# Optimization experiments

Hardware: AMD Instinct MI355X
Metric: run time of the kernel (lower is better)

Reference implementation:

```python
import jax
import jax.numpy as jnp
from jax import lax
import numpy as np

D_MODEL = 1024
BATCH = 8
SEQ = 2048
DEPTH = 1
DEC_BATCH = 128
DEC_SEQ = 8

PLE_DIM = 256
D_CONV = D_MODEL // 2
CONV_WIDTH = 31
N_DN_HEADS = 4
DN_HEAD_DIM = 128
D_DN = N_DN_HEADS * DN_HEAD_DIM
SHORT_CONV = 4
CHUNK = 64
D_MIX = D_CONV + D_DN
D_IN = 3 * D_CONV + 4 * D_DN + 2 * N_DN_HEADS
EPS = 1e-6


def rms_norm(x, g):
    xf = x.astype(jnp.float32)
    y = xf * lax.rsqrt(jnp.mean(xf * xf, axis=-1, keepdims=True) + EPS)
    return (y * g.astype(jnp.float32)).astype(x.dtype)


def layer_norm(x, g, b):
    xf = x.astype(jnp.float32)
    xc = xf - jnp.mean(xf, axis=-1, keepdims=True)
    y = xc * lax.rsqrt(jnp.mean(xc * xc, axis=-1, keepdims=True) + EPS)
    return (y * g.astype(jnp.float32) + b.astype(jnp.float32)).astype(x.dtype)


def l2_normalize(x):
    xf = x.astype(jnp.float32)
    return xf * lax.rsqrt(jnp.sum(xf * xf, axis=-1, keepdims=True) + EPS)


def causal_depthwise_conv(x, buf, w):
    width, ch = w.shape
    xc = jnp.concatenate([buf.astype(x.dtype), x], axis=1)
    y = lax.conv_general_dilated(xc, w[:, None, :].astype(x.dtype), window_strides=(1,),
                                 padding='VALID', dimension_numbers=('NWC', 'WIO', 'NWC'),
                                 feature_group_count=ch)
    return y, xc[:, xc.shape[1] - (width - 1):]


def gated_delta_rule(q, k, v, g, beta, s0):
    bsz, seqlen, nh, dk = q.shape
    dv = v.shape[-1]
    c = min(CHUNK, seqlen)
    n = -(-seqlen // c)
    pad = n * c - seqlen

    def blocks(t):
        t = t.astype(jnp.float32)
        t = jnp.pad(t, [(0, 0), (0, pad)] + [(0, 0)] * (t.ndim - 2))
        t = t.reshape((bsz, n, c) + t.shape[2:])
        return jnp.moveaxis(t, 3, 1)

    qb, kb, vb, gb, bb = blocks(q), blocks(k), blocks(v), blocks(g), blocks(beta)
    gc = jnp.cumsum(gb, axis=-1)
    incl = jnp.tril(jnp.ones((c, c), dtype=bool))
    strict = jnp.tril(jnp.ones((c, c), dtype=bool), -1)
    diff = gc[..., :, None] - gc[..., None, :]
    decay = jnp.where(incl, jnp.exp(jnp.where(incl, diff, 0.0)), 0.0)
    k_beta = kb * bb[..., None]
    a_mat = jnp.where(strict, jnp.einsum('bhnid,bhnjd->bhnij', k_beta, kb) * decay, 0.0)
    eye = jnp.broadcast_to(jnp.eye(c, dtype=jnp.float32), a_mat.shape)
    rhs = jnp.concatenate([vb * bb[..., None], k_beta * jnp.exp(gc)[..., None]], axis=-1)
    sol = lax.linalg.triangular_solve(eye + a_mat, rhs, left_side=True, lower=True,
                                      unit_diagonal=True)
    u, w = sol[..., :dv], sol[..., dv:]
    qk = jnp.einsum('bhnid,bhnjd->bhnij', qb, kb) * decay
    q_dec = qb * jnp.exp(gc)[..., None]
    k_dec = kb * jnp.exp(gc[..., -1:] - gc)[..., None]
    g_last = jnp.exp(gc[..., -1])

    def step(s, inp):
        qd, kd, uc, wc, qkc, gl = inp
        v_new = uc - jnp.einsum('bhik,bhkv->bhiv', wc, s)
        o = jnp.einsum('bhik,bhkv->bhiv', qd, s) + jnp.einsum('bhij,bhjv->bhiv', qkc, v_new)
        s = s * gl[..., None, None] + jnp.einsum('bhik,bhiv->bhkv', kd, v_new)
        return s, o

    xs = (jnp.moveaxis(q_dec, 2, 0), jnp.moveaxis(k_dec, 2, 0), jnp.moveaxis(u, 2, 0),
          jnp.moveaxis(w, 2, 0), jnp.moveaxis(qk, 2, 0), jnp.moveaxis(g_last, 2, 0))
    s_final, o = lax.scan(step, s0.astype(jnp.float32), xs)
    o = jnp.moveaxis(o, 0, 2)
    o = jnp.moveaxis(o, 1, 3).reshape(bsz, n * c, nh, dv)[:, :seqlen]
    return o, s_final


def hybrid_layer(x, p_emb, conv_buf, dn_buf, s0, norm_mix_g, w_in, conv_dw_w, conv_dw_b,
                 conv_ln_g, conv_ln_b, conv_pw_w, dn_conv_w, dn_a_log, dn_dt_bias, dn_norm_g,
                 w_out, ple_norm_g, ple_gate_w, ple_proj_w):
    bsz, seqlen, _ = x.shape
    h = rms_norm(x, norm_mix_g)
    proj = h @ w_in
    cuts = [int(i) for i in np.cumsum([D_CONV, D_CONV, D_CONV, 3 * D_DN, D_DN, N_DN_HEADS])]
    glu_a, glu_b, c_gate, qkv, z, b_raw, a_raw = jnp.split(proj, cuts, axis=-1)

    u = glu_a * jax.nn.sigmoid(glu_b)
    c, new_conv_buf = causal_depthwise_conv(u, conv_buf, conv_dw_w)
    c = jax.nn.silu(layer_norm(c + conv_dw_b, conv_ln_g, conv_ln_b))
    c = (c @ conv_pw_w) * jax.nn.silu(c_gate)

    qkv_c, new_dn_buf = causal_depthwise_conv(qkv, dn_buf, dn_conv_w)
    qkv_c = jax.nn.silu(qkv_c)
    q, k, v = jnp.split(qkv_c, 3, axis=-1)
    heads = (bsz, seqlen, N_DN_HEADS, DN_HEAD_DIM)
    q = l2_normalize(q.reshape(heads)) * (DN_HEAD_DIM ** -0.5)
    k = l2_normalize(k.reshape(heads))
    v = v.reshape(heads)
    beta = jax.nn.sigmoid(b_raw.astype(jnp.float32))
    g = -jnp.exp(dn_a_log.astype(jnp.float32)) * jax.nn.softplus(
        a_raw.astype(jnp.float32) + dn_dt_bias.astype(jnp.float32))
    o, s_new = gated_delta_rule(q, k, v, g, beta, s0)
    o = rms_norm(o.astype(x.dtype), dn_norm_g) * jax.nn.silu(z.reshape(heads))

    mix = jnp.concatenate([c, o.reshape(bsz, seqlen, D_DN)], axis=-1) @ w_out
    x = x + mix

    gate = jax.nn.sigmoid(rms_norm(x, ple_norm_g) @ ple_gate_w)
    x = x + gate * (p_emb.astype(x.dtype) @ ple_proj_w)
    return x, new_conv_buf, new_dn_buf, s_new


def setup_inputs(seed: int = 0) -> dict:
    key = jax.random.key(seed)
    ks = jax.random.split(key, 24)
    nrm = lambda k, shape, s: jax.random.normal(k, shape, jnp.float32) * s
    dt = jnp.exp(jax.random.uniform(ks[13], (DEPTH, N_DN_HEADS), jnp.float32,
                                    np.log(1e-3), np.log(1e-1)))
    return {
        'x_prompt': nrm(ks[0], (BATCH, SEQ, D_MODEL), 1.0),
        'x_sample': nrm(ks[1], (DEC_BATCH, DEC_SEQ, D_MODEL), 1.0),
        'state_conv': nrm(ks[2], (DEPTH, DEC_BATCH, CONV_WIDTH - 1, D_CONV), 0.5),
        'state_dn_conv': nrm(ks[3], (DEPTH, DEC_BATCH, SHORT_CONV - 1, 3 * D_DN), 1.0),
        'state_dn_S': nrm(ks[4], (DEPTH, DEC_BATCH, N_DN_HEADS, DN_HEAD_DIM, DN_HEAD_DIM), 0.1),
        'p_prompt': nrm(ks[5], (DEPTH, BATCH, SEQ, PLE_DIM), 1.0),
        'p_sample': nrm(ks[6], (DEPTH, DEC_BATCH, DEC_SEQ, PLE_DIM), 1.0),
        'norm_mix_g': 1.0 + nrm(ks[7], (DEPTH, D_MODEL), 0.02),
        'w_in': nrm(ks[8], (DEPTH, D_MODEL, D_IN), D_MODEL ** -0.5),
        'conv_dw_w': nrm(ks[9], (DEPTH, CONV_WIDTH, D_CONV), CONV_WIDTH ** -0.5),
        'conv_dw_b': nrm(ks[10], (DEPTH, D_CONV), 0.02),
        'conv_ln_g': 1.0 + nrm(ks[11], (DEPTH, D_CONV), 0.02),
        'conv_ln_b': nrm(ks[12], (DEPTH, D_CONV), 0.02),
        'conv_pw_w': nrm(ks[14], (DEPTH, D_CONV, D_CONV), D_CONV ** -0.5),
        'dn_conv_w': nrm(ks[15], (DEPTH, SHORT_CONV, 3 * D_DN), SHORT_CONV ** -0.5),
        'dn_a_log': jnp.log(jax.random.uniform(ks[16], (DEPTH, N_DN_HEADS), jnp.float32, 1.0, 16.0)),
        'dn_dt_bias': dt + jnp.log(-jnp.expm1(-dt)),
        'dn_norm_g': 1.0 + nrm(ks[17], (DEPTH, DN_HEAD_DIM), 0.02),
        'w_out': nrm(ks[18], (DEPTH, D_MIX, D_MODEL), D_MIX ** -0.5),
        'ple_norm_g': 1.0 + nrm(ks[19], (DEPTH, D_MODEL), 0.02),
        'ple_gate_w': nrm(ks[20], (DEPTH, D_MODEL, D_MODEL), D_MODEL ** -0.5),
        'ple_proj_w': nrm(ks[21], (DEPTH, PLE_DIM, D_MODEL), PLE_DIM ** -0.5),
        'final_norm_g': 1.0 + nrm(ks[22], (D_MODEL,), 0.02),
    }


def reference(x_prompt, x_sample, state_conv, state_dn_conv, state_dn_S, p_prompt, p_sample,
              norm_mix_g, w_in, conv_dw_w, conv_dw_b, conv_ln_g, conv_ln_b, conv_pw_w,
              dn_conv_w, dn_a_log, dn_dt_bias, dn_norm_g, w_out, ple_norm_g, ple_gate_w,
              ple_proj_w, final_norm_g):
    xp, xs = x_prompt, x_sample
    bp = x_prompt.shape[0]
    cp, dp, sp, cs, ds, ss = [], [], [], [], [], []
    for i in range(DEPTH):
        lw = (norm_mix_g[i], w_in[i], conv_dw_w[i], conv_dw_b[i], conv_ln_g[i], conv_ln_b[i],
              conv_pw_w[i], dn_conv_w[i], dn_a_log[i], dn_dt_bias[i], dn_norm_g[i], w_out[i],
              ple_norm_g[i], ple_gate_w[i], ple_proj_w[i])
        zc = jnp.zeros((bp, CONV_WIDTH - 1, D_CONV), xp.dtype)
        zd = jnp.zeros((bp, SHORT_CONV - 1, 3 * D_DN), xp.dtype)
        zs = jnp.zeros((bp, N_DN_HEADS, DN_HEAD_DIM, DN_HEAD_DIM), jnp.float32)
        xp, c1, d1, s1 = hybrid_layer(xp, p_prompt[i], zc, zd, zs, *lw)
        xs, c2, d2, s2 = hybrid_layer(xs, p_sample[i], state_conv[i], state_dn_conv[i],
                                      state_dn_S[i], *lw)
        cp.append(c1); dp.append(d1); sp.append(s1)
        cs.append(c2); ds.append(d2); ss.append(s2)
    y_prompt = rms_norm(xp, final_norm_g)
    y_sample = rms_norm(xs, final_norm_g)
    new_conv_prompt = jnp.stack(cp)
    new_dn_conv_prompt = jnp.stack(dp)
    new_S_prompt = jnp.stack(sp)
    new_conv_sample = jnp.stack(cs)
    new_dn_conv_sample = jnp.stack(ds)
    new_S_sample = jnp.stack(ss)
    return (y_prompt, y_sample, new_conv_prompt, new_dn_conv_prompt, new_S_prompt,
            new_conv_sample, new_dn_conv_sample, new_S_sample)
```

## Files before the change

kernel.hip:

```cpp
#include <hip/hip_runtime.h>
#include <hip/hip_bf16.h>
#include <cstdio>
#include <cstdint>

typedef __attribute__((ext_vector_type(8))) short bf16x8;
typedef __attribute__((ext_vector_type(4))) float f32x4;
typedef unsigned short u16;
#ifndef PROBE_DUP
#define PROBE_DUP -1
#endif

constexpr int DM = 1024, NP = 16384, NS = 1024, NT = 17408, SEQ = 2048;
constexpr int DIN = 3592, DPJ = 3584;
constexpr int C_GLUA = 0, C_GLUB = 512, C_GATE = 1024, C_QKV = 1536, C_Z = 3072;
constexpr float EPS = 1e-6f;

constexpr int NF_P = 52, NF_S = 17;
constexpr size_t FRAG_P_BYTES = (size_t)NF_P * 1024, FRAG_S_BYTES = (size_t)NF_S * 1024;
constexpr size_t UF_P_BYTES = 32 * 1024, UF_S_BYTES = 8 * 1024;

constexpr size_t al256(size_t x) { return (x + 255) & ~(size_t)255; }
constexpr size_t WS_X = 0;
constexpr size_t WS_PROJ = WS_X + (size_t)NT * 1024 * 2;
constexpr size_t WS_FRAG = WS_PROJ + (size_t)NT * DPJ * 2;
// ... 76 lines not shown
  const int lrow = tid >> 3, lch = tid & 7;
  const u16* gA = A + (size_t)lrow * lda + lch * 8;
  const u16* gB = B + (size_t)lrow * ldb + lch * 8;
  const int soff = lrow * 128 + ((lch ^ (lrow & 7)) << 4);
#define GLOAD(...) GLOAD_I(__VA_ARGS__)
#define SSTORE(...) SSTORE_I(__VA_ARGS__)
#define GLOAD_I(a0_, a1_, a2_, a3_, b0_, b1_, b2_, b3_, kt_)             \
  {                                                                     \
    a0_ = *(const uint4*)(gA + (kt_) * 64);                             \
    a1_ = *(const uint4*)(gA + (size_t)32 * lda + (kt_) * 64);          \
    if (MH == 4) {                                                      \
      a2_ = *(const uint4*)(gA + (size_t)64 * lda + (kt_) * 64);        \
      a3_ = *(const uint4*)(gA + (size_t)96 * lda + (kt_) * 64);        \
    }                                                                   \
    b0_ = *(const uint4*)(gB + (kt_) * 64);                             \
    b1_ = *(const uint4*)(gB + (size_t)32 * ldb + (kt_) * 64);          \
    b2_ = *(const uint4*)(gB + (size_t)64 * ldb + (kt_) * 64);          \
    b3_ = *(const uint4*)(gB + (size_t)96 * ldb + (kt_) * 64);          \
  }
#define SSTORE_I(a0_, a1_, a2_, a3_, b0_, b1_, b2_, b3_, buf_)           \
  {                                                                     \
    char* sa_ = smem + (buf_) * 32768 + soff;                           \
    *(uint4*)(sa_) = a0_;                                               \
    *(uint4*)(sa_ + 4096) = a1_;                                        \
    if (MH == 4) {                                                      \
      *(uint4*)(sa_ + 8192) = a2_;                                      \
      *(uint4*)(sa_ + 12288) = a3_;                                     \
    }                                                                   \
    *(uint4*)(sa_ + 16384) = b0_;                                       \
    *(uint4*)(sa_ + 16384 + 4096) = b1_;                                \
    *(uint4*)(sa_ + 16384 + 8192) = b2_;                                \
    *(uint4*)(sa_ + 16384 + 12288) = b3_;                               \
  }
#define GEMM_COMPUTE(buf_)                                                                   \
  {                                                                                          \
    const char* sa = smem + (buf_) * 32768;                                                  \
    const char* sb = sa + 16384;                                                             \
    _Pragma("unroll") for (int ks = 0; ks < 2; ++ks) {                                       \
      bf16x8 af[4], bfr[4];                                                                  \
      _Pragma("unroll") for (int t = 0; t < 4; ++t) {                                        \
        if (t < MH) {                                                                        \
          int ra_ = wm * (16 * MH) + t * 16 + m;                                             \
          af[t] = *(const bf16x8*)(sa + ra_ * 128 + (((ks * 4 + g) ^ (ra_ & 7)) << 4));      \
        }                                                                                    \
        int rb_ = wn * 64 + t * 16 + m;                                                      \
        bfr[t] = *(const bf16x8*)(sb + rb_ * 128 + (((ks * 4 + g) ^ (rb_ & 7)) << 4));       \
      }                                                                                      \
      _Pragma("unroll") for (int mt = 0; mt < MH; ++mt)                                      \
        _Pragma("unroll") for (int nt = 0; nt < 4; ++nt) acc[mt][nt] = MFMA(bfr[nt], af[mt], acc[mt][nt]); \
    }                                                                                        \
  }
#define SETX ra0, ra1, ra2, ra3, rb0, rb1, rb2, rb3
#define SETY rc0, rc1, rc2, rc3, rd0, rd1, rd2, rd3
  __syncthreads();
  if (DEEP) {
    GLOAD(SETX, 0)
    GLOAD(SETY, 1)
    SSTORE(SETX, 0)
    __syncthreads();
#pragma unroll 1
    for (int kt = 0; kt < nkt; kt += 2) {
      if (kt + 2 < nkt) GLOAD(SETX, kt + 2)
      GEMM_COMPUTE(0)
      SSTORE(SETY, 1)
      __syncthreads();
      if (kt + 3 < nkt) GLOAD(SETY, kt + 3)
      GEMM_COMPUTE(1)
      if (kt + 2 < nkt) SSTORE(SETX, 0)
      __syncthreads();
    }
  } else {
    GLOAD(SETX, 0)
    SSTORE(SETX, 0)
    __syncthreads();
#pragma unroll 1
    for (int kt = 0; kt < nkt; ++kt) {
      if (kt + 1 < nkt) GLOAD(SETX, kt + 1)
      GEMM_COMPUTE(kt & 1)
      if (kt + 1 < nkt) SSTORE(SETX, (kt + 1) & 1)
      __syncthreads();
    }
  }
}
__device__ __forceinline__ void gemm128_pre(const u16* __restrict__ A, int lda, const u16* __restrict__ B, int ldb,
                                        int K, char* smem, f32x4 (&acc)[4][4],
                                            const uint4& q0, const uint4& q1, const uint4& q2, const uint4& q3,
                                            const uint4& q4, const uint4& q5, const uint4& q6, const uint4& q7) {
  constexpr bool DEEP = false; constexpr int MH = 4;
  const int tid = threadIdx.x, lane = tid & 63, wave = tid >> 6;
  const int wm = wave >> 1, wn = wave & 1, m = lane & 15, g = lane >> 4;
  const int nkt = K >> 6;
  uint4 ra0, ra1, ra2, ra3, rb0, rb1, rb2, rb3;
  uint4 rc0, rc1, rc2, rc3, rd0, rd1, rd2, rd3;
  const int lrow = tid >> 3, lch = tid & 7;
  const u16* gA = A + (size_t)lrow * lda + lch * 8;
  const u16* gB = B + (size_t)lrow * ldb + lch * 8;
  const int soff = lrow * 128 + ((lch ^ (lrow & 7)) << 4);
#define GLOAD(...) GLOAD_I(__VA_ARGS__)
#define SSTORE(...) SSTORE_I(__VA_ARGS__)
#define GLOAD_I(a0_, a1_, a2_, a3_, b0_, b1_, b2_, b3_, kt_)             \
  {                                                                     \
    a0_ = *(const uint4*)(gA + (kt_) * 64);                             \
    a1_ = *(const uint4*)(gA + (size_t)32 * lda + (kt_) * 64);          \
    if (MH == 4) {                                                      \
      a2_ = *(const uint4*)(gA + (size_t)64 * lda + (kt_) * 64);        \
      a3_ = *(const uint4*)(gA + (size_t)96 * lda + (kt_) * 64);        \
    }                                                                   \
    b0_ = *(const uint4*)(gB + (kt_) * 64);                             \
    b1_ = *(const uint4*)(gB + (size_t)32 * ldb + (kt_) * 64);          \
    b2_ = *(const uint4*)(gB + (size_t)64 * ldb + (kt_) * 64);          \
    b3_ = *(const uint4*)(gB + (size_t)96 * ldb + (kt_) * 64);          \
  }
#define SSTORE_I(a0_, a1_, a2_, a3_, b0_, b1_, b2_, b3_, buf_)           \
  {                                                                     \
    char* sa_ = smem + (buf_) * 32768 + soff;                           \
    *(uint4*)(sa_) = a0_;                                               \
    *(uint4*)(sa_ + 4096) = a1_;                                        \
    if (MH == 4) {                                                      \
      *(uint4*)(sa_ + 8192) = a2_;                                      \
      *(uint4*)(sa_ + 12288) = a3_;                                     \
    }                                                                   \
    *(uint4*)(sa_ + 16384) = b0_;                                       \
    *(uint4*)(sa_ + 16384 + 4096) = b1_;                                \
    *(uint4*)(sa_ + 16384 + 8192) = b2_;                                \
    *(uint4*)(sa_ + 16384 + 12288) = b3_;                               \
  }
#define GEMM_COMPUTE(buf_)                                                                   \
  {                                                                                          \
    const char* sa = smem + (buf_) * 32768;                                                  \
    const char* sb = sa + 16384;                                                             \
    _Pragma("unroll") for (int ks = 0; ks < 2; ++ks) {                                       \
      bf16x8 af[4], bfr[4];                                                                  \
      _Pragma("unroll") for (int t = 0; t < 4; ++t) {                                        \
        if (t < MH) {                                                                        \
          int ra_ = wm * (16 * MH) + t * 16 + m;                                             \
          af[t] = *(const bf16x8*)(sa + ra_ * 128 + (((ks * 4 + g) ^ (ra_ & 7)) << 4));      \
        }                                                                                    \
        int rb_ = wn * 64 + t * 16 + m;                                                      \
        bfr[t] = *(const bf16x8*)(sb + rb_ * 128 + (((ks * 4 + g) ^ (rb_ & 7)) << 4));       \
      }                                                                                      \
      _Pragma("unroll") for (int mt = 0; mt < MH; ++mt)                                      \
        _Pragma("unroll") for (int nt = 0; nt < 4; ++nt) acc[mt][nt] = MFMA(bfr[nt], af[mt], acc[mt][nt]); \
    }                                                                                        \
  }
#define SETX ra0, ra1, ra2, ra3, rb0, rb1, rb2, rb3
#define SETY rc0, rc1, rc2, rc3, rd0, rd1, rd2, rd3
  __syncthreads();
  if (DEEP) {
    GLOAD(SETX, 0)
    GLOAD(SETY, 1)
    SSTORE(SETX, 0)
    __syncthreads();
#pragma unroll 1
    for (int kt = 0; kt < nkt; kt += 2) {
      if (kt + 2 < nkt) GLOAD(SETX, kt + 2)
      GEMM_COMPUTE(0)
      SSTORE(SETY, 1)
      __syncthreads();
      if (kt + 3 < nkt) GLOAD(SETY, kt + 3)
      GEMM_COMPUTE(1)
      if (kt + 2 < nkt) SSTORE(SETX, 0)
      __syncthreads();
    }
  } else {
    ra0 = q0; ra1 = q1; ra2 = q2; ra3 = q3; rb0 = q4; rb1 = q5; rb2 = q6; rb3 = q7;
    SSTORE(SETX, 0)
    __syncthreads();
#pragma unroll 1
    for (int kt = 0; kt < nkt; ++kt) {
      if (kt + 1 < nkt) GLOAD(SETX, kt + 1)
      GEMM_COMPUTE(kt & 1)
      if (kt + 1 < nkt) SSTORE(SETX, (kt + 1) & 1)
      __syncthreads();
    }
  }
}
#define GEMM_EPILOGUE_M(acc, m0, n0, MH_, ...)                                             \
  {                                                                                        \
    const int lane_ = threadIdx.x & 63, wave_ = threadIdx.x >> 6;                          \
    const int wm_ = wave_ >> 1, wn_ = wave_ & 1, m_ = lane_ & 15, g_ = lane_ >> 4;         \
    _Pragma("unroll") for (int mt = 0; mt < (MH_); ++mt) {                                 \
      const int row = (m0) + wm_ * (16 * (MH_)) + mt * 16 + m_;                            \
      _Pragma("unroll") for (int nt = 0; nt < 4; ++nt) {                                   \
        const int col = (n0) + wn_ * 64 + nt * 16 + g_ * 4;                                \
        f32x4 v = acc[mt][nt];                                                             \
        __VA_ARGS__                                                                        \
      }                                                                                    \
    }                                                                                      \
  }
#define GEMM_EPILOGUE(acc, m0, n0, ...) GEMM_EPILOGUE_M(acc, m0, n0, 4, __VA_ARGS__)

__device__ __forceinline__ void transpose_tile(const float* __restrict__ src, int lds_, const float* __restrict__ gv, u16* __restrict__ dst,
                               int ldd, int k0, int n0, char* smem) {
  float* t = (float*)smem;
  const int tid = threadIdx.x;
  __syncthreads();
#pragma unroll
  for (int it = 0; it < 4; ++it) {
    int k = (tid >> 4) + it * 16, n = (tid & 15) * 4;
    float4 v = *(const float4*)(src + (size_t)(k0 + k) * lds_ + n0 + n);
    float gg = gv ? gv[k0 + k] : 1.f;
    t[k * 65 + n + 0] = v.x * gg; t[k * 65 + n + 1] = v.y * gg; t[k * 65 + n + 2] = v.z * gg; t[k * 65 + n + 3] = v.w * gg;
  }
  __syncthreads();
#pragma unroll
  for (int it = 0; it < 2; ++it) {
    int n = (tid >> 3) + it * 32, kc = (tid & 7) * 8;
    uint32_t w[4];
#pragma unroll
    for (int e = 0; e < 4; ++e) w[e] = pack2(t[(kc + 2 * e) * 65 + n], t[(kc + 2 * e + 1) * 65 + n]);
    *(uint4*)(dst + (size_t)(n0 + n) * ldd + k0 + kc) = make_uint4(w[0], w[1], w[2], w[3]);
  }
}

__device__ __forceinline__ void phase0(const Params& p, int bid, int nb, char* smem) {
  const int tid = threadIdx.x, lane = tid & 63, wave = tid >> 6;
  u16* xb = (u16*)(p.ws + WS_X);
  float* r1 = (float*)(p.ws + WS_R1);
  float* ab = (float*)(p.ws + WS_AB);
  float* ss2 = (float*)(p.ws + WS_SS2);
  float* ss3 = (float*)(p.ws + WS_SS3);
  for (int i = bid * 256 + tid; i < NT; i += nb * 256) { ss2[i] = 0.f; ss3[i] = 0.f; }
  {
    u16* pb = (u16*)(p.ws + WS_PB2);
  for (int i = bid * 256 + tid; i < NT * 32; i += nb * 256) {
    int row = i >> 5, c = (i & 31) * 8;
    const float* pr = row < NP ? p.p_prompt + (size_t)row * 256 : p.p_sample + (size_t)(row - NP) * 256;
    float4 a = *(const float4*)(pr + c), bq = *(const float4*)(pr + c + 4);
    *(uint4*)(pb + (size_t)row * 256 + c) = make_uint4(pack2(a.x, a.y), pack2(a.z, a.w), pack2(bq.x, bq.y), pack2(bq.z, bq.w));
  }
  }
  for (int it = bid; it < 1536; it += nb) {
    if (it < 896) { int kt = it / 56, nt = it % 56; transpose_tile(p.w_in, DIN, p.norm_mix_g, (u16*)(p.ws + WS_WIN), 1024, kt * 64, nt * 64, smem); }
    else if (it < 960) { int j = it - 896; transpose_tile(p.conv_pw_w, 512, nullptr, (u16*)(p.ws + WS_PW), 512, (j >> 3) * 64, (j & 7) * 64, smem); }
    else if (it < 1216) { int j = it - 960; transpose_tile(p.w_out, 1024, nullptr, (u16*)(p.ws + WS_WOUT), 1024, (j >> 4) * 64, (j & 15) * 64, smem); }
    else if (it < 1472) { int j = it - 1216; transpose_tile(p.ple_gate_w, 1024, p.ple_norm_g, (u16*)(p.ws + WS_GATE), 1024, (j >> 4) * 64, (j & 15) * 64, smem); }
    else { int j = it - 1472; transpose_tile(p.ple_proj_w, 1024, nullptr, (u16*)(p.ws + WS_PPROJ), 256, (j >> 4) * 64, (j & 15) * 64, smem); }
  }
  float* tl = (float*)smem;
  __syncthreads();
#pragma unroll
  for (int it = 0; it < 4; ++it) {
    int k = tid + it * 256;
    const float4* wt = (const float4*)(p.w_in + (size_t)k * DIN + DPJ);
    float4 w0 = wt[0], w1 = wt[1];
    float gg = p.norm_mix_g[k];
    tl[0 * 1024 + k] = w0.x * gg; tl[1 * 1024 + k] = w0.y * gg; tl[2 * 1024 + k] = w0.z * gg; tl[3 * 1024 + k] = w0.w * gg;
    tl[4 * 1024 + k] = w1.x * gg; tl[5 * 1024 + k] = w1.y * gg; tl[6 * 1024 + k] = w1.z * gg; tl[7 * 1024 + k] = w1.w * gg;
  }
  __syncthreads();
  for (int row = bid * 4 + wave; row < NT; row += nb * 4) {
    const float* xr = xrow(p, row);
    float ss = 0.f;
    float d[8] = {0, 0, 0, 0, 0, 0, 0, 0};
#pragma unroll
    for (int it = 0; it < 4; ++it) {
      int k = it * 256 + lane * 4;
      float4 v = *(const float4*)(xr + k);
      ss += v.x * v.x + v.y * v.y + v.z * v.z + v.w * v.w;
      *(uint2*)(xb + (size_t)row * 1024 + k) = make_uint2(pack2(v.x, v.y), pack2(v.z, v.w));
#pragma unroll
      for (int j = 0; j < 8; ++j) {
        float4 w = *(const float4*)(tl + j * 1024 + k);
        d[j] += v.x * w.x + v.y * w.y + v.z * w.z + v.w * w.w;
      }
    }
    ss = wave_sum(ss);
#pragma unroll
    for (int j = 0; j < 8; ++j) d[j] = wave_sum(d[j]);
    float r = rsqrtf(ss * (1.f / 1024.f) + EPS);
    if (lane == 0) {
      r1[row] = r;
      *(float4*)(ab + (size_t)row * 8) = make_float4(d[0] * r, d[1] * r, d[2] * r, d[3] * r);
      *(float4*)(ab + (size_t)row * 8 + 4) = make_float4(d[4] * r, d[5] * r, d[6] * r, d[7] * r);
    }
  }
}

struct TileWalk { int q, step, total, mbase, nN; bool banded; };
__device__ __forceinline__ TileWalk tile_walk(int nN, int bid, int nb) {
  TileWalk w; w.nN = nN;
  if ((nb & 7) == 0) { w.banded = true; w.q = bid >> 3; w.step = nb >> 3; w.total = 17 * nN; w.mbase = 17 * (bid & 7); }
  else { w.banded = false; w.q = bid; w.step = nb; w.total = 136 * nN; w.mbase = 0; }
  return w;
}
__device__ __forceinline__ void tile_get(const TileWalk& w, int q, int& mt, int& nt) {
  if (w.banded) {
    if (q < 9 * w.nN) { mt = w.mbase + q % 9; nt = q / 9; }
    else { int q2 = q - 9 * w.nN; mt = w.mbase + 9 + (q2 & 7); nt = q2 >> 3; }
  } else { mt = q / w.nN; nt = q % w.nN; }
}
__device__ __forceinline__ void phase1(const Params& p, int bid, int nb, char* smem) {
  const u16* xb = (const u16*)(p.ws + WS_X);
  const u16* wt = (const u16*)(p.ws + WS_WIN);
  const float* r1 = (const float*)(p.ws + WS_R1);
  u16* proj = (u16*)(p.ws + WS_PROJ);
  const TileWalk tw = tile_walk(28, bid, nb);
  const int lrow = threadIdx.x >> 3, lch = threadIdx.x & 7;
  uint4 q0, q1, q2, q3, q4, q5, q6, q7;
#define G1_PRELOAD(m0_, n0_)                                                              \
  {                                                                                       \
    const u16* ga_ = xb + (size_t)((m0_) + lrow) * 1024 + lch * 8;                        \
    const u16* gb_ = wt + (size_t)((n0_) + lrow) * 1024 + lch * 8;                        \
    q0 = *(const uint4*)(ga_);             q1 = *(const uint4*)(ga_ + 32 * 1024);         \
    q2 = *(const uint4*)(ga_ + 64 * 1024); q3 = *(const uint4*)(ga_ + 96 * 1024);         \
    q4 = *(const uint4*)(gb_);             q5 = *(const uint4*)(gb_ + 32 * 1024);         \
    q6 = *(const uint4*)(gb_ + 64 * 1024); q7 = *(const uint4*)(gb_ + 96 * 1024);         \
  }
  int t = tw.q;
  if (t < tw.total) {
    int mt_, nt_;
    tile_get(tw, t, mt_, nt_);
    G1_PRELOAD(mt_ * 128, nt_ * 128)
  }
#pragma unroll 1
  for (; t < tw.total; t += tw.step) {
    int mt_, nt_;
    tile_get(tw, t, mt_, nt_);
    const int m0 = mt_ * 128, n0 = nt_ * 128;
    f32x4 acc[4][4];
#pragma unroll
    for (int i = 0; i < 4; ++i)
#pragma unroll
      for (int j = 0; j < 4; ++j) acc[i][j] = f32x4{0, 0, 0, 0};
    gemm128_pre(xb + (size_t)m0 * 1024, 1024, wt + (size_t)n0 * 1024, 1024, 1024, smem, acc, q0, q1, q2, q3, q4, q5, q6, q7);
    float rpre[4];
    GEMM_EPILOGUE(acc, m0, n0, { (void)v; if (nt == 0) rpre[mt] = r1[row]; })
    if (t + tw.step < tw.total) {
      int mt2, nt2;
      tile_get(tw, t + tw.step, mt2, nt2);
      G1_PRELOAD(mt2 * 128, nt2 * 128)
    }
    GEMM_EPILOGUE(acc, m0, n0, {
      const float r = rpre[mt];
      *(uint2*)(proj + (size_t)row * DPJ + col) = make_uint2(pack2(v[0] * r, v[1] * r), pack2(v[2] * r, v[3] * r));
    })
  }
}

template <bool SAMPLE>
__device__ __forceinline__ void conv_tile(const Params& p, int item, char* smem) {
  constexpr int NTK = SAMPLE ? 8 : 32;
  const int tid = threadIdx.x, lane = tid & 63, wave = tid >> 6;
  const u16* proj = (const u16*)(p.ws + WS_PROJ);
  u16* cact = (u16*)((char*)p.out + YS_CACT);
  int b, pos0, row0;
  if (SAMPLE) { b = item; pos0 = 0; row0 = NP + b * 8; }
  else { b = item >> 6; pos0 = (item & 63) * 32; row0 = b * SEQ + pos0; }
  float* Y = (float*)smem;
  const float* cw_ = p.conv_dw_w;
  const float* lng_ = p.conv_ln_g;
  const float* lnb_ = p.conv_ln_b;
  const float* cb_ = p.conv_dw_b;
  asm volatile("" : "+s"(cw_), "+s"(lng_), "+s"(lnb_), "+s"(cb_));
  const bool write_tail = SAMPLE || ((item & 63) == 63);
  constexpr int NR = NTK + 30, GR = 16, NG = (NR + GR - 1) / GR;
  __syncthreads();
#pragma unroll 1
  for (int cp = 0; cp < 2; ++cp) {
    const int c0 = tid + cp * 256;
    float w0[31];
#pragma unroll
    for (int j = 0; j < 31; ++j) w0[j] = cw_[j * 512 + c0];
    float a0[NTK];
#pragma unroll
    for (int t = 0; t < NTK; ++t) a0[t] = 0.f;
    uint32_t ca[GR], cb[GR], na[GR], nb2[GR];
#define CONV_LOAD(r_, A_, B_)                                                                   \
  {                                                                                             \
    A_ = 0; B_ = 0;                                                                             \
    if ((r_) < NR) {                                                                            \
      if (SAMPLE && (r_) < 30) {                                                                \
        A_ = __float_as_uint(p.state_conv[((size_t)b * 30 + (r_)) * 512 + c0]);                 \
      } else {                                                                                  \
        int pos_ = pos0 - 30 + (r_);                                                            \
        int pc_ = pos_ < 0 ? 0 : pos_;                                                          \
        size_t prow_ = SAMPLE ? (size_t)(row0 + (r_) - 30) : (size_t)(b * SEQ + pc_);           \
        uint32_t la_ = proj[prow_ * DPJ + C_GLUA + c0];                                         \
        uint32_t lb_ = proj[prow_ * DPJ + C_GLUB + c0];                                         \
        A_ = (!SAMPLE && pos_ < 0) ? 0u : la_;                                                  \
        B_ = (!SAMPLE && pos_ < 0) ? 0u : lb_;                                                  \
      }                                                                                         \
    }                                                                                           \
  }
#pragma unroll
    for (int rr = 0; rr < GR; ++rr) CONV_LOAD(rr, ca[rr], cb[rr])
#pragma unroll
    for (int gq = 0; gq < NG; ++gq) {
      if (gq + 1 < NG) {
#pragma unroll
        for (int rr = 0; rr < GR; ++rr) CONV_LOAD((gq + 1) * GR + rr, na[rr], nb2[rr])
      }
#pragma unroll
      for (int rr = 0; rr < GR; ++rr) {
        const int r = gq * GR + rr;
        if (r < NR) {
          float u0;
          if (SAMPLE && r < 30) u0 = __uint_as_float(ca[rr]);
          else u0 = bf2f((u16)ca[rr]) * sigmoidf_(bf2f((u16)cb[rr]));
          if (SAMPLE) {
            if (r >= 8) p.out[O_NCS + ((size_t)b * 30 + (r - 8)) * 512 + c0] = u0;
          } else {
            if (write_tail && r >= 32) p.out[O_NCP + ((size_t)b * 30 + (r - 32)) * 512 + c0] = u0;
          }
#pragma unroll
          for (int t = 0; t < NTK; ++t) {
            if (r - t >= 0 && r - t <= 30) a0[t] += w0[r - t] * u0;
          }
        }
      }
#pragma unroll
      for (int rr = 0; rr < GR; ++rr) { ca[rr] = na[rr]; cb[rr] = nb2[rr]; }
      __builtin_amdgcn_sched_barrier(0);
    }
    const float bias = cb_[c0];
#pragma unroll
    for (int t = 0; t < NTK; ++t) Y[t * 512 + c0] = a0[t] + bias;
// ... 447 lines not shown
  constexpr int TOUCH_AHEAD = 8;
  uint32_t TA = 0, TB = 0, tsink = 0;
#define SEQP_TOUCH(T_, hs_)                                                                     \
  {                                                                                             \
    tsink ^= T_;                                                                                \
    const int ht_ = (hs_) + TOUCH_AHEAD;                                                        \
    if (ht_ < NH) {                                                                             \
      const int c64_ = ht_ >> 1, hf_ = ht_ & 1;                                                 \
      const uint32_t* fl_ = (const uint32_t*)(fa0 + (size_t)c64_ * (FRAG_P_BYTES / 16) + hf_ * NV);  \
      const uint32_t* ul_ = (const uint32_t*)(uf0 + (size_t)c64_ * (UF_P_BYTES / 16));            \
      uint32_t t0_ = (tid < 208) ? fl_[tid * 32] : 0u;                                          \
      uint32_t t1_ = (tid < 64) ? ul_[(((half * 4 + (tid >> 4)) * 4 + 2 * hf_ + ((tid >> 3) & 1)) * 64) * 4 + (tid & 7) * 32] : 0u; \
      T_ = t0_ ^ t1_;                                                                           \
    }                                                                                           \
  }
#define SEQP_LOAD(P_, U_, G_, hs_)                                                              \
  {                                                                                             \
    const int c64_ = (hs_) >> 1, hf_ = (hs_) & 1;                                               \
    const uint4* fa_ = fa0 + (size_t)c64_ * (FRAG_P_BYTES / 16) + hf_ * NV;                     \
    _Pragma("unroll") for (int q = 0; q < NPRE; ++q) {                                          \
      int idx = tid + q * 256;                                                                  \
      P_[q] = (idx < NV) ? fa_[idx] : make_uint4(0, 0, 0, 0);                                   \
    }                                                                                           \
    const float4* uf_ = uf0 + (size_t)c64_ * (UF_P_BYTES / 16);                                 \
    _Pragma("unroll") for (int mt = 0; mt < 2; ++mt) {                                          \
      float4 t = uf_[(s * 4 + 2 * hf_ + mt) * 64 + lane];                                       \
      U_[mt] = f32x4{t.x, t.y, t.z, t.w};                                                       \
    }                                                                                           \
  }
#define SEQP_STEP(P_, U_, G_, T_, hs_, buf_)                                                        \
  {                                                                                             \
    uint4* Lb = L + (buf_) * NV;                                                                \
    _Pragma("unroll") for (int q = 0; q < NPRE; ++q) {                                          \
      int idx = tid + q * 256;                                                                  \
      if (idx < NV) Lb[idx] = P_[q];                                                            \
    }                                                                                           \
    f32x4 accV[2], accO[2];                                                                     \
    accV[0] = U_[0]; accV[1] = U_[1];                                                           \
    accO[0] = f32x4{0, 0, 0, 0}; accO[1] = f32x4{0, 0, 0, 0};                                   \
    __syncthreads();                                                                            \
    const float gl = gls[(hs_)];                                                                \
    if ((hs_) + 2 < NH) SEQP_LOAD(P_, U_, G_, (hs_) + 2)                                        \
    bf16x8 Sb[4];                                                                               \
    _Pragma("unroll") for (int ks = 0; ks < 4; ++ks)                                            \
      Sb[ks] = mk8(pack2(S[2 * ks][0], S[2 * ks][1]), pack2(S[2 * ks][2], S[2 * ks][3]),        \
                   pack2(S[2 * ks + 1][0], S[2 * ks + 1][1]), pack2(S[2 * ks + 1][2], S[2 * ks + 1][3])); \
    _Pragma("unroll") for (int mt = 0; mt < 2; ++mt)                                            \
      _Pragma("unroll") for (int ks = 0; ks < 4; ++ks) {                                        \
        accV[mt] = MFMA(u4_to_b8(Lb[(W_OFF + mt * 4 + ks) * 64 + lane]), Sb[ks], accV[mt]);     \
        accO[mt] = MFMA(u4_to_b8(Lb[(Q_OFF + mt * 4 + ks) * 64 + lane]), Sb[ks], accO[mt]);     \
      }                                                                                         \
    __builtin_amdgcn_sched_barrier(0);                                                          \
    bf16x8 Vb = mk8(pack2(accV[0][0], accV[0][1]), pack2(accV[0][2], accV[0][3]),               \
                    pack2(accV[1][0], accV[1][1]), pack2(accV[1][2], accV[1][3]));              \
    _Pragma("unroll") for (int mt = 0; mt < 2; ++mt)                                            \
      accO[mt] = MFMA(u4_to_b8(Lb[(QK_OFF + mt) * 64 + lane]), Vb, accO[mt]);                   \
    _Pragma("unroll") for (int dt = 0; dt < 8; ++dt) {                                          \
      S[dt] = S[dt] * gl;                                                                       \
      S[dt] = MFMA(u4_to_b8(Lb[(KD_OFF + dt) * 64 + lane]), Vb, S[dt]);                         \
    }                                                                                           \
    const int rowc = row00 + (hs_) * 32;                                                        \
    _Pragma("unroll") for (int mt = 0; mt < 2; ++mt)                                            \
      _Pragma("unroll") for (int r = 0; r < 4; ++r)                                             \
        ofp[(size_t)(rowc + 16 * mt + 4 * g + r) * 512 + h * 128 + 16 * s + n] = f2bf(accO[mt][r]);   \
  }
  __syncthreads();
  float* gls = (float*)(smem + 2 * NV * 16);
  if (tid < 64) gls[tid] = glast[tid];
  SEQP_LOAD(PA, UA, GA, 0)
  SEQP_LOAD(PB, UB, GB, 1)
#pragma unroll 1
  for (int hs = 0; hs < NH; hs += 2) {
    SEQP_STEP(PA, UA, GA, TA, hs, 0)
    SEQP_STEP(PB, UB, GB, TB, hs + 1, 1)
  }
  float* so = p.out + O_NSP + (size_t)bh * 16384;
#pragma unroll
  for (int dt = 0; dt < 8; ++dt)
#pragma unroll
    for (int r = 0; r < 4; ++r) so[(16 * dt + 4 * g + r) * 128 + 16 * s + n] = S[dt][r];
  __syncthreads();
}

__device__ __forceinline__ void g2_tile(const Params& p, int t, char* smem) {
  const u16* cact = (const u16*)((const char*)p.out + YS_CACT);
  const u16* pw = (const u16*)(p.ws + WS_PW);
  const u16* proj = (const u16*)(p.ws + WS_PROJ);
  u16* cmix = (u16*)(p.ws + WS_CMIX);
  int m0 = (t >> 2) * 128, n0 = (t & 3) * 128;
  f32x4 acc[4][4];
#pragma unroll
  for (int i = 0; i < 4; ++i)
#pragma unroll
    for (int j = 0; j < 4; ++j) acc[i][j] = f32x4{0, 0, 0, 0};
  gemm128(cact + (size_t)m0 * 512, 512, pw + (size_t)n0 * 512, 512, 512, smem, acc);
  uint2 gpre[4][4];
  GEMM_EPILOGUE(acc, m0, n0, { (void)v; gpre[mt][nt] = *(const uint2*)(proj + (size_t)row * DPJ + C_GATE + col); })
  GEMM_EPILOGUE(acc, m0, n0, {
    uint2 gv = gpre[mt][nt];
    float o0 = v[0] * siluf_(bflo(gv.x)), o1 = v[1] * siluf_(bfhi(gv.x));
    float o2 = v[2] * siluf_(bflo(gv.y)), o3 = v[3] * siluf_(bfhi(gv.y));
    *(uint2*)(cmix + (size_t)row * 512 + col) = make_uint2(pack2(o0, o1), pack2(o2, o3));
  })
}


__device__ __forceinline__ void phase4(const Params& p, int bid, int nb, char* smem) {
#pragma unroll 1
  for (int it = bid; it < 544; it += nb) g2_tile(p, it, smem);
  const int tid = threadIdx.x, lane = tid & 63, wave = tid >> 6;
  const u16* ofp = (const u16*)(p.ws + WS_X);
  const u16* proj = (const u16*)(p.ws + WS_PROJ);
  u16* omix = (u16*)(p.ws + WS_OMIX);
  const int nheavy4 = (544 > nb && 544 < 2 * nb) ? 544 - nb : 0;
  if (bid < nheavy4) return;
  const int ob = bid - nheavy4, onb = nb - nheavy4;
  for (int row = ob * 4 + wave; row < NT; row += onb * 4) {
    const uint4 ov = *(const uint4*)(ofp + (size_t)row * 512 + lane * 8);
    float o[8] = {bflo(ov.x), bfhi(ov.x), bflo(ov.y), bfhi(ov.y), bflo(ov.z), bfhi(ov.z), bflo(ov.w), bfhi(ov.w)};
    float ss = 0.f;
#pragma unroll
    for (int e = 0; e < 8; ++e) ss += o[e] * o[e];
    ss += __shfl_xor(ss, 1); ss += __shfl_xor(ss, 2); ss += __shfl_xor(ss, 4); ss += __shfl_xor(ss, 8);
    float r = rsqrtf(ss * (1.f / 128.f) + EPS);
    uint4 zv = *(const uint4*)(proj + (size_t)row * DPJ + C_Z + lane * 8);
    float z[8] = {bflo(zv.x), bfhi(zv.x), bflo(zv.y), bfhi(zv.y), bflo(zv.z), bfhi(zv.z), bflo(zv.w), bfhi(zv.w)};
    float4 g0 = *(const float4*)(p.dn_norm_g + (lane & 15) * 8), g1 = *(const float4*)(p.dn_norm_g + (lane & 15) * 8 + 4);
    float gg[8] = {g0.x, g0.y, g0.z, g0.w, g1.x, g1.y, g1.z, g1.w};
    float y[8];
#pragma unroll
    for (int e = 0; e < 8; ++e) y[e] = o[e] * r * gg[e] * siluf_(z[e]);
    *(uint4*)(omix + (size_t)row * 512 + lane * 8) = make_uint4(pack2(y[0], y[1]), pack2(y[2], y[3]), pack2(y[4], y[5]), pack2(y[6], y[7]));
  }
}

__device__ __forceinline__ void ple_tile(const Params& p, int t, char* smem) {
  const u16* pb = (const u16*)(p.ws + WS_PB2);
  const u16* pp = (const u16*)(p.ws + WS_PPROJ);
  u16* pl = (u16*)(p.ws + WS_PL);
  int m0 = (t >> 3) * 128, n0 = (t & 7) * 128;
  f32x4 acc[4][4];
#pragma unroll
  for (int i = 0; i < 4; ++i)
#pragma unroll
    for (int j = 0; j < 4; ++j) acc[i][j] = f32x4{0, 0, 0, 0};
  gemm128<false>(pb + (size_t)m0 * 256, 256, pp + (size_t)n0 * 256, 256, 256, smem, acc);
  GEMM_EPILOGUE(acc, m0, n0, {
    *(uint2*)(pl + (size_t)row * 1024 + col) = make_uint2(pack2(v[0], v[1]), pack2(v[2], v[3]));
  })
}

template <int MH>
__device__ __forceinline__ void g3_unit(const Params& p, int m0, int n0, char* smem, bool do_atomic) {
  const u16* cmix = (const u16*)(p.ws + WS_CMIX);
  const u16* omix = (const u16*)(p.ws + WS_OMIX);
  const u16* wo = (const u16*)(p.ws + WS_WOUT);
  u16* x1b = (u16*)(p.ws + WS_X);
  float* ss2 = (float*)(p.ws + WS_SS2);
  float* y = p.out + O_Y;
  f32x4 acc[4][4];
#pragma unroll
  for (int i = 0; i < 4; ++i)
#pragma unroll
    for (int j = 0; j < 4; ++j) acc[i][j] = f32x4{0, 0, 0, 0};
  gemm128<false, MH>(cmix + (size_t)m0 * 512, 512, wo + (size_t)n0 * 1024, 1024, 512, smem, acc);
  gemm128<false, MH>(omix + (size_t)m0 * 512, 512, wo + (size_t)n0 * 1024 + 512, 1024, 512, smem, acc);
  float rs[4] = {0, 0, 0, 0};
  float4 xpre[4][4];
  GEMM_EPILOGUE_M(acc, m0, n0, MH, { (void)v; xpre[mt][nt] = *(const float4*)(xrow(p, row) + col); })
  GEMM_EPILOGUE_M(acc, m0, n0, MH, {
    float4 xv = xpre[mt][nt];
    float o0 = xv.x + v[0], o1 = xv.y + v[1], o2 = xv.z + v[2], o3 = xv.w + v[3];
    *(uint2*)(x1b + (size_t)row * 1024 + col) = make_uint2(pack2(o0, o1), pack2(o2, o3));
    rs[mt] += o0 * o0 + o1 * o1 + o2 * o2 + o3 * o3;
  })
  {
    const int lane = threadIdx.x & 63, wave = threadIdx.x >> 6;
#pragma unroll
    for (int mt = 0; mt < MH; ++mt) {
      float sq = rs[mt];
      sq += __shfl_xor(sq, 16); sq += __shfl_xor(sq, 32);
      if (lane < 16 && do_atomic) atomicAdd(&ss2[m0 + (wave >> 1) * (16 * MH) + mt * 16 + lane], sq);
    }
  }
}

template <int MH>
__device__ __forceinline__ void g4_unit(const Params& p, int m0, int n0, char* smem, bool do_atomic) {
  const u16* x1b = (const u16*)(p.ws + WS_X);
  const u16* pl = (const u16*)(p.ws + WS_PL);
  const u16* gt = (const u16*)(p.ws + WS_GATE);
  const float* ss2 = (const float*)(p.ws + WS_SS2);
  float* ss3 = (float*)(p.ws + WS_SS3);
  const float* y = p.out + O_Y;
  u16* x2b = (u16*)(p.ws + WS_X2B);
  f32x4 acc[4][4];
#pragma unroll
// ... 241 lines not shown
```

Baseline: 652.7 us.

## Split tail pointwise-GEMM tiles into half-height tiles and drop G1 operand preload

```diff
diff --git a/kernel.hip b/kernel.hip
--- a/kernel.hip
+++ b/kernel.hip
@@ -182,99 +182,6 @@
     }
   }
 }
-__device__ __forceinline__ void gemm128_pre(const u16* __restrict__ A, int lda, const u16* __restrict__ B, int ldb,
-                                        int K, char* smem, f32x4 (&acc)[4][4],
-                                            const uint4& q0, const uint4& q1, const uint4& q2, const uint4& q3,
-                                            const uint4& q4, const uint4& q5, const uint4& q6, const uint4& q7) {
-  constexpr bool DEEP = false; constexpr int MH = 4;
-  const int tid = threadIdx.x, lane = tid & 63, wave = tid >> 6;
-  const int wm = wave >> 1, wn = wave & 1, m = lane & 15, g = lane >> 4;
-  const int nkt = K >> 6;
-  uint4 ra0, ra1, ra2, ra3, rb0, rb1, rb2, rb3;
-  uint4 rc0, rc1, rc2, rc3, rd0, rd1, rd2, rd3;
-  const int lrow = tid >> 3, lch = tid & 7;
-  const u16* gA = A + (size_t)lrow * lda + lch * 8;
-  const u16* gB = B + (size_t)lrow * ldb + lch * 8;
-  const int soff = lrow * 128 + ((lch ^ (lrow & 7)) << 4);
-#define GLOAD(...) GLOAD_I(__VA_ARGS__)
-#define SSTORE(...) SSTORE_I(__VA_ARGS__)
-#define GLOAD_I(a0_, a1_, a2_, a3_, b0_, b1_, b2_, b3_, kt_)             \
-  {                                                                     \
-    a0_ = *(const uint4*)(gA + (kt_) * 64);                             \
-    a1_ = *(const uint4*)(gA + (size_t)32 * lda + (kt_) * 64);          \
-    if (MH == 4) {                                                      \
-      a2_ = *(const uint4*)(gA + (size_t)64 * lda + (kt_) * 64);        \
-      a3_ = *(const uint4*)(gA + (size_t)96 * lda + (kt_) * 64);        \
-    }                                                                   \
-    b0_ = *(const uint4*)(gB + (kt_) * 64);                             \
-    b1_ = *(const uint4*)(gB + (size_t)32 * ldb + (kt_) * 64);          \
-    b2_ = *(const uint4*)(gB + (size_t)64 * ldb + (kt_) * 64);          \
-    b3_ = *(const uint4*)(gB + (size_t)96 * ldb + (kt_) * 64);          \
-  }
-#define SSTORE_I(a0_, a1_, a2_, a3_, b0_, b1_, b2_, b3_, buf_)           \
-  {                                                                     \
-    char* sa_ = smem + (buf_) * 32768 + soff;                           \
-    *(uint4*)(sa_) = a0_;                                               \
-    *(uint4*)(sa_ + 4096) = a1_;                                        \
-    if (MH == 4) {                                                      \
-      *(uint4*)(sa_ + 8192) = a2_;                                      \
-      *(uint4*)(sa_ + 12288) = a3_;                                     \
-    }                                                                   \
-    *(uint4*)(sa_ + 16384) = b0_;                                       \
-    *(uint4*)(sa_ + 16384 + 4096) = b1_;                                \
-    *(uint4*)(sa_ + 16384 + 8192) = b2_;                                \
-    *(uint4*)(sa_ + 16384 + 12288) = b3_;                               \
-  }
-#define GEMM_COMPUTE(buf_)                                                                   \
-  {                                                                                          \
-    const char* sa = smem + (buf_) * 32768;                                                  \
-    const char* sb = sa + 16384;                                                             \
-    _Pragma("unroll") for (int ks = 0; ks < 2; ++ks) {                                       \
-      bf16x8 af[4], bfr[4];                                                                  \
-      _Pragma("unroll") for (int t = 0; t < 4; ++t) {                                        \
-        if (t < MH) {                                                                        \
-          int ra_ = wm * (16 * MH) + t * 16 + m;                                             \
-          af[t] = *(const bf16x8*)(sa + ra_ * 128 + (((ks * 4 + g) ^ (ra_ & 7)) << 4));      \
-        }                                                                                    \
-        int rb_ = wn * 64 + t * 16 + m;                                                      \
-        bfr[t] = *(const bf16x8*)(sb + rb_ * 128 + (((ks * 4 + g) ^ (rb_ & 7)) << 4));       \
-      }                                                                                      \
-      _Pragma("unroll") for (int mt = 0; mt < MH; ++mt)                                      \
-        _Pragma("unroll") for (int nt = 0; nt < 4; ++nt) acc[mt][nt] = MFMA(bfr[nt], af[mt], acc[mt][nt]); \
-    }                                                                                        \
-  }
-#define SETX ra0, ra1, ra2, ra3, rb0, rb1, rb2, rb3
-#define SETY rc0, rc1, rc2, rc3, rd0, rd1, rd2, rd3
-  __syncthreads();
-  if (DEEP) {
-    GLOAD(SETX, 0)
-    GLOAD(SETY, 1)
-    SSTORE(SETX, 0)
-    __syncthreads();
-#pragma unroll 1
-    for (int kt = 0; kt < nkt; kt += 2) {
-      if (kt + 2 < nkt) GLOAD(SETX, kt + 2)
-      GEMM_COMPUTE(0)
-      SSTORE(SETY, 1)
-      __syncthreads();
-      if (kt + 3 < nkt) GLOAD(SETY, kt + 3)
-      GEMM_COMPUTE(1)
-      if (kt + 2 < nkt) SSTORE(SETX, 0)
-      __syncthreads();
-    }
-  } else {
-    ra0 = q0; ra1 = q1; ra2 = q2; ra3 = q3; rb0 = q4; rb1 = q5; rb2 = q6; rb3 = q7;
-    SSTORE(SETX, 0)
-    __syncthreads();
-#pragma unroll 1
-    for (int kt = 0; kt < nkt; ++kt) {
-      if (kt + 1 < nkt) GLOAD(SETX, kt + 1)
-      GEMM_COMPUTE(kt & 1)
-      if (kt + 1 < nkt) SSTORE(SETX, (kt + 1) & 1)
-      __syncthreads();
-    }
-  }
-}
 #define GEMM_EPILOGUE_M(acc, m0, n0, MH_, ...)                                             \
   {                                                                                        \
     const int lane_ = threadIdx.x & 63, wave_ = threadIdx.x >> 6;                          \
@@ -396,43 +303,18 @@
   const float* r1 = (const float*)(p.ws + WS_R1);
   u16* proj = (u16*)(p.ws + WS_PROJ);
   const TileWalk tw = tile_walk(28, bid, nb);
-  const int lrow = threadIdx.x >> 3, lch = threadIdx.x & 7;
-  uint4 q0, q1, q2, q3, q4, q5, q6, q7;
-#define G1_PRELOAD(m0_, n0_)                                                              \
-  {                                                                                       \
-    const u16* ga_ = xb + (size_t)((m0_) + lrow) * 1024 + lch * 8;                        \
-    const u16* gb_ = wt + (size_t)((n0_) + lrow) * 1024 + lch * 8;                        \
-    q0 = *(const uint4*)(ga_);             q1 = *(const uint4*)(ga_ + 32 * 1024);         \
-    q2 = *(const uint4*)(ga_ + 64 * 1024); q3 = *(const uint4*)(ga_ + 96 * 1024);         \
-    q4 = *(const uint4*)(gb_);             q5 = *(const uint4*)(gb_ + 32 * 1024);         \
-    q6 = *(const uint4*)(gb_ + 64 * 1024); q7 = *(const uint4*)(gb_ + 96 * 1024);         \
-  }
-  int t = tw.q;
-  if (t < tw.total) {
+  for (int t = tw.q; t < tw.total; t += tw.step) {
     int mt_, nt_;
     tile_get(tw, t, mt_, nt_);
-    G1_PRELOAD(mt_ * 128, nt_ * 128)
-  }
-#pragma unroll 1
-  for (; t < tw.total; t += tw.step) {
-    int mt_, nt_;
-    tile_get(tw, t, mt_, nt_);
-    const int m0 = mt_ * 128, n0 = nt_ * 128;
+    int m0 = mt_ * 128, n0 = nt_ * 128;
     f32x4 acc[4][4];
 #pragma unroll
     for (int i = 0; i < 4; ++i)
 #pragma unroll
       for (int j = 0; j < 4; ++j) acc[i][j] = f32x4{0, 0, 0, 0};
-    gemm128_pre(xb + (size_t)m0 * 1024, 1024, wt + (size_t)n0 * 1024, 1024, 1024, smem, acc, q0, q1, q2, q3, q4, q5, q6, q7);
-    float rpre[4];
-    GEMM_EPILOGUE(acc, m0, n0, { (void)v; if (nt == 0) rpre[mt] = r1[row]; })
-    if (t + tw.step < tw.total) {
-      int mt2, nt2;
-      tile_get(tw, t + tw.step, mt2, nt2);
-      G1_PRELOAD(mt2 * 128, nt2 * 128)
-    }
+    gemm128(xb + (size_t)m0 * 1024, 1024, wt + (size_t)n0 * 1024, 1024, 1024, smem, acc);
     GEMM_EPILOGUE(acc, m0, n0, {
-      const float r = rpre[mt];
+      float r = r1[row];
       *(uint2*)(proj + (size_t)row * DPJ + col) = make_uint2(pack2(v[0] * r, v[1] * r), pack2(v[2] * r, v[3] * r));
     })
   }
@@ -1046,21 +928,21 @@
   __syncthreads();
 }
 
-__device__ __forceinline__ void g2_tile(const Params& p, int t, char* smem) {
+template <int MH>
+__device__ __forceinline__ void g2_tile(const Params& p, int m0, int n0, char* smem) {
   const u16* cact = (const u16*)((const char*)p.out + YS_CACT);
   const u16* pw = (const u16*)(p.ws + WS_PW);
   const u16* proj = (const u16*)(p.ws + WS_PROJ);
   u16* cmix = (u16*)(p.ws + WS_CMIX);
-  int m0 = (t >> 2) * 128, n0 = (t & 3) * 128;
   f32x4 acc[4][4];
 #pragma unroll
   for (int i = 0; i < 4; ++i)
 #pragma unroll
     for (int j = 0; j < 4; ++j) acc[i][j] = f32x4{0, 0, 0, 0};
-  gemm128(cact + (size_t)m0 * 512, 512, pw + (size_t)n0 * 512, 512, 512, smem, acc);
+  gemm128<false, MH>(cact + (size_t)m0 * 512, 512, pw + (size_t)n0 * 512, 512, 512, smem, acc);
   uint2 gpre[4][4];
-  GEMM_EPILOGUE(acc, m0, n0, { (void)v; gpre[mt][nt] = *(const uint2*)(proj + (size_t)row * DPJ + C_GATE + col); })
-  GEMM_EPILOGUE(acc, m0, n0, {
+  GEMM_EPILOGUE_M(acc, m0, n0, MH, { (void)v; gpre[mt][nt] = *(const uint2*)(proj + (size_t)row * DPJ + C_GATE + col); })
+  GEMM_EPILOGUE_M(acc, m0, n0, MH, {
     uint2 gv = gpre[mt][nt];
     float o0 = v[0] * siluf_(bflo(gv.x)), o1 = v[1] * siluf_(bfhi(gv.x));
     float o2 = v[2] * siluf_(bflo(gv.y)), o3 = v[3] * siluf_(bfhi(gv.y));
@@ -1070,13 +952,19 @@
 
 
 __device__ __forceinline__ void phase4(const Params& p, int bid, int nb, char* smem) {
-#pragma unroll 1
-  for (int it = bid; it < 544; it += nb) g2_tile(p, it, smem);
+  const int nfull4 = (544 / nb) * nb, rem4 = 544 - nfull4;
+  const int nhalf4 = (2 * rem4 <= nb) ? 2 * rem4 : 0;
+#pragma unroll 1
+  for (int it = bid; it < (nhalf4 > 0 ? nfull4 : 544); it += nb) g2_tile<4>(p, (it >> 2) * 128, (it & 3) * 128, smem);
+  if (bid < nhalf4) {
+    const int it = nfull4 + (bid >> 1);
+    g2_tile<2>(p, (it >> 2) * 128 + (bid & 1) * 64, (it & 3) * 128, smem);
+  }
   const int tid = threadIdx.x, lane = tid & 63, wave = tid >> 6;
   const u16* ofp = (const u16*)(p.ws + WS_X);
   const u16* proj = (const u16*)(p.ws + WS_PROJ);
   u16* omix = (u16*)(p.ws + WS_OMIX);
-  const int nheavy4 = (544 > nb && 544 < 2 * nb) ? 544 - nb : 0;
+  const int nheavy4 = nhalf4 > 0 ? nhalf4 : ((544 > nb && 544 < 2 * nb) ? 544 - nb : 0);
   if (bid < nheavy4) return;
   const int ob = bid - nheavy4, onb = nb - nheavy4;
   for (int row = ob * 4 + wave; row < NT; row += onb * 4) {
```

Result: no change. 645.6 us (-1.1%).
